# Optimization experiments

Hardware: AMD Instinct MI355X
Metric: run time of the kernel (lower is better)

Reference implementation:

```python
"""Hybrid bidirectional encoder trunk: DEPTH interleaved post-norm (DeepNorm) layers.

Layer i uses token mixer (i mod 2): 0 = chunked gMLP spatial gating, 1 = LongNet-style
dilated sliding-window attention with partial rotary. Every layer is followed by a dense
SwiGLU FFN and a gated per-layer input embedding.

The same parameter arrays are applied to two request groups:
  x_prompt (BATCH, SEQ, D_MODEL), p_prompt (DEPTH, BATCH, SEQ, 256) -> y_prompt (BATCH, SEQ, D_MODEL)
  x_sample (DEC_BATCH, DEC_SEQ, D_MODEL), p_sample (DEPTH, DEC_BATCH, DEC_SEQ, 256) -> y_sample
"""
import jax, jax.numpy as jnp
from jax import lax

D_MODEL = 2048
BATCH = 16
SEQ = 2048
DEPTH = 2
DEC_BATCH = 2
DEC_SEQ = 16384

N_MIXERS = 2
N_A_LAYERS = (DEPTH + 1) // 2
N_B_LAYERS = DEPTH // 2
CHUNK = 128
GMLP_WIDTH = D_MODEL
GMLP_GROUPS = 16
GMLP_GROUP_DIM = GMLP_WIDTH // GMLP_GROUPS
HEAD_DIM = 128
HEADS_PER_GROUP = 8
DILATION_PAIRS = ((128, 1), (512, 4), (2048, 16))
N_DIL_GROUPS = len(DILATION_PAIRS)
ATTN_WIDTH = HEADS_PER_GROUP * HEAD_DIM
ROT_DIM = HEAD_DIM // 4
ROPE_THETA = 500000.0
NEG_BIG = -1e30
D_FF = ((8 * D_MODEL + 3 * 256 - 1) // (3 * 256)) * 256
PLE_DIM = 256
DEEPNORM_ALPHA = (2.0 * DEPTH) ** 0.25
DEEPNORM_BETA = (8.0 * DEPTH) ** -0.25
LN_EPS = 1e-5


def layer_norm(x, g, b):
    xf = x.astype(jnp.float32)
    mu = jnp.mean(xf, axis=-1, keepdims=True)
    var = jnp.mean(jnp.square(xf - mu), axis=-1, keepdims=True)
    y = (xf - mu) * lax.rsqrt(var + LN_EPS)
    return (y * g.astype(jnp.float32) + b.astype(jnp.float32)).astype(x.dtype)


def rotary_partial(t, pos):
    half = ROT_DIM // 2
    inv_freq = ROPE_THETA ** (-jnp.arange(0, ROT_DIM, 2, dtype=jnp.float32) / ROT_DIM)
    ang = pos.astype(jnp.float32)[:, None] * inv_freq[None, :]
    cos = jnp.cos(ang)[None, :, None, :]
    sin = jnp.sin(ang)[None, :, None, :]
    tr = t[..., :ROT_DIM].astype(jnp.float32)
    t1, t2 = tr[..., :half], tr[..., half:]
    rot = jnp.concatenate([t1 * cos - t2 * sin, t1 * sin + t2 * cos], axis=-1)
    return jnp.concatenate([rot.astype(t.dtype), t[..., ROT_DIM:]], axis=-1)


def banded_attention(q, k, v, half):
    """Bidirectional banded attention |i - j| <= half on sequences of length L.
    q, k, v: (Bp, L, H, Dh). Returns normalised output (Bp, L, H, Dh) and lse (Bp, L, H)."""
    bp, L, H, dh = q.shape
    blk = 2 * half
    nb = -(-L // blk)
    lp = nb * blk
    qp = jnp.pad(q, ((0, 0), (0, lp - L), (0, 0), (0, 0))).reshape(bp, nb, blk, H, dh)
    pad_k = ((0, 0), (half, lp - L + half), (0, 0), (0, 0))
    kp = jnp.pad(k, pad_k).reshape(bp, nb + 1, blk, H, dh)
    vp = jnp.pad(v, pad_k).reshape(bp, nb + 1, blk, H, dh)
    kwin = jnp.concatenate([kp[:, :-1], kp[:, 1:]], axis=2)
    vwin = jnp.concatenate([vp[:, :-1], vp[:, 1:]], axis=2)
    s = jnp.einsum('bnqhd,bnkhd->bnhqk', qp.astype(jnp.float32), kwin.astype(jnp.float32))
    a = jnp.arange(blk)[:, None]
    c = jnp.arange(2 * blk)[None, :]
    rel = c - a
    band = (rel >= 0) & (rel <= 2 * half)
    j = jnp.arange(nb)[:, None, None] * blk + c[None] - half
    mask = band[None] & (j >= 0) & (j < L)
    s = jnp.where(mask[None, :, None], s, NEG_BIG)
    m = jnp.max(s, axis=-1, keepdims=True)
    p = jnp.exp(s - m)
    den = jnp.sum(p, axis=-1)
    o = jnp.einsum('bnhqk,bnkhd->bnqhd', p, vwin.astype(jnp.float32))
    o = o / jnp.transpose(den, (0, 1, 3, 2))[..., None]
    lse = jnp.transpose(m[..., 0] + jnp.log(den), (0, 1, 3, 2))
    o = o.reshape(bp, lp, H, dh)[:, :L]
    lse = lse.reshape(bp, lp, H)[:, :L]
    return o, lse


def dilated_group(q, k, v, dil, half):
    """Keys gathered by stride dil: residue classes p mod dil form subsequences on which
    query p attends p + m*dil for |m| <= half. q, k, v: (B, S, H, Dh)."""
    b, s, h, dh = q.shape
    L = s // dil

    def to_sub(t):
        return jnp.transpose(t.reshape(b, L, dil, h, dh), (0, 2, 1, 3, 4)).reshape(b * dil, L, h, dh)

    o, lse = banded_attention(to_sub(q), to_sub(k), to_sub(v), half)
    o = jnp.transpose(o.reshape(b, dil, L, h, dh), (0, 2, 1, 3, 4)).reshape(b, s, h, dh)
    lse = jnp.transpose(lse.reshape(b, dil, L, h), (0, 2, 1, 3)).reshape(b, s, h)
    return o, lse


def dilated_attention(x, w_qkv, w_o, pos):
    b, s, _ = x.shape
    qkv = (x @ w_qkv).reshape(b, s, N_DIL_GROUPS, 3, HEADS_PER_GROUP, HEAD_DIM)
    outs, lses = [], []
    for g, (window, dil) in enumerate(DILATION_PAIRS):
        q = rotary_partial(qkv[:, :, g, 0], pos) * (HEAD_DIM ** -0.5)
        k = rotary_partial(qkv[:, :, g, 1], pos)
        v = qkv[:, :, g, 2]
        o, lse = dilated_group(q, k, v, dil, window // (2 * dil))
        outs.append(o)
        lses.append(lse)
    wts = jax.nn.softmax(jnp.stack(lses, axis=0), axis=0)
    o = sum(wts[g][..., None] * outs[g] for g in range(N_DIL_GROUPS))
    return o.astype(x.dtype).reshape(b, s, ATTN_WIDTH) @ w_o


def chunked_gmlp(x, w_in, ln_g, ln_b, w_s, b_s, w_o):
    b, s, _ = x.shape
    h = jax.nn.gelu(x @ w_in, approximate=False)
    u, v = jnp.split(h, 2, axis=-1)
    v = layer_norm(v, ln_g, ln_b).reshape(b, s // CHUNK, CHUNK, GMLP_GROUPS, GMLP_GROUP_DIM)
    v = jnp.einsum('gpq,bnqgc->bnpgc', w_s, v) + jnp.transpose(b_s)[:, :, None]
    return (u * v.reshape(b, s, GMLP_WIDTH)) @ w_o


def swiglu(x, w_gu, w_down):
    g, u = jnp.split(x @ w_gu, 2, axis=-1)
    return (jax.nn.silu(g) * u) @ w_down


def trunk(x, p, w_in_a, ln_v_g, ln_v_b, w_s_a, b_s_a, w_o_a, w_qkv_b, w_o_b,
          ln_mix_g, ln_mix_b, w_ffn_gu, w_ffn_down, ln_ffn_g, ln_ffn_b,
          w_ple_gate, w_ple_proj):
    pos = jnp.arange(x.shape[1], dtype=jnp.float32)
    for i in range(DEPTH):
        j = i // N_MIXERS
        if i % N_MIXERS == 0:
            mix = chunked_gmlp(x, w_in_a[j], ln_v_g[j], ln_v_b[j], w_s_a[j], b_s_a[j], w_o_a[j])
        else:
            mix = dilated_attention(x, w_qkv_b[j], w_o_b[j], pos)
        x = layer_norm(DEEPNORM_ALPHA * x + mix, ln_mix_g[i], ln_mix_b[i])
        x = layer_norm(DEEPNORM_ALPHA * x + swiglu(x, w_ffn_gu[i], w_ffn_down[i]), ln_ffn_g[i], ln_ffn_b[i])
        x = x + jax.nn.sigmoid(x @ w_ple_gate[i]) * (p[i] @ w_ple_proj[i])
    return x


def setup_inputs(seed: int = 0) -> dict:
    key = jax.random.key(seed)
    ks = jax.random.split(key, 24)
    f32 = jnp.float32

    def nrm(k, shape, scale):
        return jax.random.normal(k, shape, f32) * scale

    return {
        "x_prompt": nrm(ks[0], (BATCH, SEQ, D_MODEL), 1.0),
        "x_sample": nrm(ks[1], (DEC_BATCH, DEC_SEQ, D_MODEL), 1.0),
        "p_prompt": nrm(ks[2], (DEPTH, BATCH, SEQ, PLE_DIM), 1.0),
        "p_sample": nrm(ks[3], (DEPTH, DEC_BATCH, DEC_SEQ, PLE_DIM), 1.0),
        "w_in_a": nrm(ks[4], (N_A_LAYERS, D_MODEL, 2 * GMLP_WIDTH), D_MODEL ** -0.5),
        "ln_v_g": 1.0 + nrm(ks[5], (N_A_LAYERS, GMLP_WIDTH), 0.02),
        "ln_v_b": nrm(ks[6], (N_A_LAYERS, GMLP_WIDTH), 0.02),
        "w_s_a": nrm(ks[7], (N_A_LAYERS, GMLP_GROUPS, CHUNK, CHUNK), CHUNK ** -0.5),
        "b_s_a": 1.0 + nrm(ks[8], (N_A_LAYERS, GMLP_GROUPS, CHUNK), 0.01),
        "w_o_a": nrm(ks[9], (N_A_LAYERS, GMLP_WIDTH, D_MODEL), DEEPNORM_BETA * GMLP_WIDTH ** -0.5),
        "w_qkv_b": nrm(ks[10], (N_B_LAYERS, D_MODEL, N_DIL_GROUPS * 3 * ATTN_WIDTH), D_MODEL ** -0.5),
        "w_o_b": nrm(ks[11], (N_B_LAYERS, ATTN_WIDTH, D_MODEL), DEEPNORM_BETA * ATTN_WIDTH ** -0.5),
        "ln_mix_g": 1.0 + nrm(ks[12], (DEPTH, D_MODEL), 0.02),
        "ln_mix_b": nrm(ks[13], (DEPTH, D_MODEL), 0.02),
        "w_ffn_gu": nrm(ks[14], (DEPTH, D_MODEL, 2 * D_FF), D_MODEL ** -0.5),
        "w_ffn_down": nrm(ks[15], (DEPTH, D_FF, D_MODEL), DEEPNORM_BETA * D_FF ** -0.5),
        "ln_ffn_g": 1.0 + nrm(ks[16], (DEPTH, D_MODEL), 0.02),
        "ln_ffn_b": nrm(ks[17], (DEPTH, D_MODEL), 0.02),
        "w_ple_gate": nrm(ks[18], (DEPTH, D_MODEL, D_MODEL), D_MODEL ** -0.5),
        "w_ple_proj": nrm(ks[19], (DEPTH, PLE_DIM, D_MODEL), 0.5 * PLE_DIM ** -0.5),
    }


def reference(x_prompt, x_sample, p_prompt, p_sample, w_in_a, ln_v_g, ln_v_b, w_s_a, b_s_a,
              w_o_a, w_qkv_b, w_o_b, ln_mix_g, ln_mix_b, w_ffn_gu, w_ffn_down, ln_ffn_g,
              ln_ffn_b, w_ple_gate, w_ple_proj):
    y_prompt = trunk(x_prompt, p_prompt, w_in_a, ln_v_g, ln_v_b, w_s_a, b_s_a, w_o_a, w_qkv_b,
                     w_o_b, ln_mix_g, ln_mix_b, w_ffn_gu, w_ffn_down, ln_ffn_g, ln_ffn_b,
                     w_ple_gate, w_ple_proj)
    y_sample = trunk(x_sample, p_sample, w_in_a, ln_v_g, ln_v_b, w_s_a, b_s_a, w_o_a, w_qkv_b,
                     w_o_b, ln_mix_g, ln_mix_b, w_ffn_gu, w_ffn_down, ln_ffn_g, ln_ffn_b,
                     w_ple_gate, w_ple_proj)
    return (y_prompt, y_sample)
```

## Files before the change

### kernel.hip

```cpp
#include <hip/hip_runtime.h>
#include <cstdio>
#include <cstdint>
namespace pg8 {
#define PG8_LAS __attribute__((address_space(3)))
typedef unsigned short bf16_t;
typedef short bf16x8 __attribute__((ext_vector_type(8)));
typedef float f32x4 __attribute__((ext_vector_type(4)));
typedef unsigned u32x4 __attribute__((ext_vector_type(4)));
constexpr int BM = 256, BK = 64, HALF = 128, HTB = HALF * BK * 2  , STAGE_BYTES = 8 * HTB, NXCD = 8, WGM = 8;

__host__ __device__ __forceinline__ int lds_byte(int r, int c) { const int st = (r >> 4) * 2 + (c >> 5), rr = r & 15, cc = c & 31, ob = rr * 64 + cc * 2; return st * 1024 + (ob ^ (((ob >> 9) & 1) << 5)); }
__host__ __device__ __forceinline__ void stage_rc(int b, int& R, int& C) { const int st = b / 1024, sb = b % 1024, swz = sb ^ (((sb >> 9) & 1) << 5); R = (st >> 1) * 16 + swz / 64; C = (st & 1) * 32 + (swz % 64) / 2; }
__host__ __device__ __forceinline__ int perm32(int rho) { const int n = rho >> 4, i = rho & 15; return 8 * (i >> 2) + 4 * n + (i & 3); }

struct Unit { int pm, pn; };
struct Gemm { const bf16_t* A; const bf16_t* Bt; int M, N, K, wid0; };

struct StaticOrder {
    int nM, nN, nwg, G, c;
    __host__ __device__ void init(int M, int N, int G_, int c_) { nM = M / BM; nN = N / BM; nwg = nM * nN; G = G_; c = c_; }
    __host__ __device__ bool next(int i, Unit& u) const {
        const long L = (long)i * G + c; if (L >= nwg) return false;
        int wgid = (int)L; { const int q = nwg / NXCD, r = nwg % NXCD, xcd = wgid % NXCD, off = wgid / NXCD; wgid = (xcd < r ? xcd * (q + 1) : r * (q + 1) + (xcd - r) * q) + off; }
        const int nig = WGM * nN, gid = wgid / nig, fm = gid * WGM, gsz = (nM - fm) < WGM ? (nM - fm) : WGM;
// ... 222 lines not shown
                        const f32x4 y0 = x0 * alpha + acc[ai][bj][m][0], y1 = x1 * alpha + acc[ai][bj][m][1];
                        u32x4 w; PG8_PACK8(w, y0, y1); *(u32x4*)(yb + off) = w;
                        PG8_ROWSUM(s[m], q[m], y0); PG8_ROWSUM(s[m], q[m], y1); }
                }
                asm volatile("" ::: "memory");
            }
#pragma unroll
            for (int m = 0; m < 4; ++m) { float ss = s[m], qq = q[m]; ss += shx(ss, 16, ln_); qq += shx(qq, 16, ln_); ss += shx(ss, 32, ln_); qq += shx(qq, 32, ln_);
                if (fq == 0) P[(ai * HALF + wr * 64 + m * 16 + fr) * 4 + wc] = (f32x2){ss, qq}; }
        }
        partials_to_st(st, u, xl, wid0);
    }
};
struct EpiGU {
    static constexpr bool PERM = true, AFTER_DRAIN = false;
    const float* st; const float* cs; const float* bw; bf16_t* H; PG8_LAS unsigned char* xl; float eps; int wid0;
    __device__ __forceinline__ void operator()(const f32x4 (&acc)[2][2][4][2], const Unit& u, int, int, int, int) const {
        const LaneId L_ = lane_id(wid0); const int wr = L_.wr, wc = L_.wc, fr = L_.fr, fq = L_.fq;
        stab_from_partials(st, u.pm, xl, eps, wid0);
        const PG8_LAS f32x2* S = (const PG8_LAS f32x2*)(xl + (STAB_OFF - RING_BYTES));
        const int row0 = u.pm * BM + wr * 64 + fr, col0 = u.pn * BM + wc * 32 + 8 * fq, hcol0 = u.pn * HALF + wc * 32 + 8 * fq;
        f32x4 csv[2][2], bwv[2][2];
#pragma unroll
        for (int bj = 0; bj < 2; ++bj)
#pragma unroll
            for (int n = 0; n < 2; ++n) { csv[bj][n] = *(const f32x4*)(cs + col0 + bj * HALF + 4 * n); bwv[bj][n] = *(const f32x4*)(bw + col0 + bj * HALF + 4 * n); }
#pragma unroll
        for (int ai = 0; ai < 2; ++ai)
#pragma unroll
            for (int m = 0; m < 4; ++m) {
                const int rl = ai * HALF + wr * 64 + m * 16 + fr; const f32x2 sr = S[rl];
                f32x4 h[2];
#pragma unroll
                for (int n = 0; n < 2; ++n) {
                    const f32x4 g = (acc[ai][0][m][n] - csv[0][n] * sr.x) * sr.y + bwv[0][n];
                    const f32x4 uu = (acc[ai][1][m][n] - csv[1][n] * sr.x) * sr.y + bwv[1][n];
#pragma unroll
                    for (int j = 0; j < 4; ++j) h[n][j] = g[j] * __builtin_amdgcn_rcpf(1.0f + __builtin_amdgcn_exp2f(-1.4426950408889634f * g[j])) * uu[j];
                }
                u32x4 w; w.x = cvt_pk16(h[0][0], h[0][1]); w.y = cvt_pk16(h[0][2], h[0][3]); w.z = cvt_pk16(h[1][0], h[1][1]); w.w = cvt_pk16(h[1][2], h[1][3]);
                *(u32x4*)(H + (size_t)(row0 + ai * HALF + m * 16) * FF + hcol0) = w;
            }
    }
};
struct EpiY2 {
    static constexpr bool PERM = true, AFTER_DRAIN = false;
    const bf16_t* y1b; bf16_t* yb; const float* st1; float* st2; const float* lng; const float* lnb; PG8_LAS unsigned char* xl; float alpha, eps; int wid0;
    __device__ __forceinline__ void operator()(const f32x4 (&acc)[2][2][4][2], const Unit& u, int, int, int, int) const {
        const LaneId L_ = lane_id(wid0); const int wr = L_.wr, wc = L_.wc, fr = L_.fr, fq = L_.fq;
        const int row0 = u.pm * BM + wr * 64 + fr, col0 = u.pn * BM + wc * 32 + 8 * fq, ln_ = fr + 16 * fq;
        u32x4 aw[4];
#pragma unroll
        for (int m = 0; m < 4; ++m) aw[m] = *(const u32x4*)(y1b + (size_t)(row0 + m * 16) * D + col0);
        stab_from_partials(st1, u.pm, xl, eps, wid0);
        const PG8_LAS f32x2* S = (const PG8_LAS f32x2*)(xl + (STAB_OFF - RING_BYTES));
        PG8_LAS f32x2* P = (PG8_LAS f32x2*)(xl + (PTAB_OFF - RING_BYTES));
#pragma unroll
        for (int ai = 0; ai < 2; ++ai) {
            float s[4] = {0.f, 0.f, 0.f, 0.f}, q[4] = {0.f, 0.f, 0.f, 0.f}; f32x2 sr[4];
#pragma unroll
            for (int m = 0; m < 4; ++m) sr[m] = S[ai * HALF + wr * 64 + m * 16 + fr];
#pragma unroll
            for (int bj = 0; bj < 2; ++bj) {
                f32x4 gv[2], bv[2];
#pragma unroll
                for (int n = 0; n < 2; ++n) { gv[n] = *(const f32x4*)(lng + col0 + bj * HALF + 4 * n); bv[n] = *(const f32x4*)(lnb + col0 + bj * HALF + 4 * n); }
                if (ai + bj > 0) {
#pragma unroll
                    for (int m = 0; m < 4; ++m) aw[m] = *(const u32x4*)(y1b + (size_t)(row0 + ai * HALF + m * 16) * D + col0 + bj * HALF);
                }
#pragma unroll
                for (int m = 0; m < 4; ++m) { const size_t off = (size_t)(row0 + ai * HALF + m * 16) * D + col0 + bj * HALF;
                    f32x4 a0, a1; PG8_UNPACK8(aw[m], a0, a1);
                    const f32x4 x0 = ((a0 - sr[m].x) * sr[m].y) * gv[0] + bv[0], x1 = ((a1 - sr[m].x) * sr[m].y) * gv[1] + bv[1];
                    const f32x4 y0 = x0 * alpha + acc[ai][bj][m][0], y1 = x1 * alpha + acc[ai][bj][m][1];
                    u32x4 w; PG8_PACK8(w, y0, y1); *(u32x4*)(yb + off) = w;
                    PG8_ROWSUM(s[m], q[m], y0); PG8_ROWSUM(s[m], q[m], y1); }
                asm volatile("" ::: "memory");
            }
#pragma unroll
            for (int m = 0; m < 4; ++m) { float ss = s[m], qq = q[m]; ss += shx(ss, 16, ln_); qq += shx(qq, 16, ln_); ss += shx(ss, 32, ln_); qq += shx(qq, 32, ln_);
                if (fq == 0) P[(ai * HALF + wr * 64 + m * 16 + fr) * 4 + wc] = (f32x2){ss, qq}; }
        }
        partials_to_st(st2, u, xl, wid0);
    }
};
struct EpiPLE {
    static constexpr bool PERM = true, AFTER_DRAIN = false;
    const bf16_t* y2b; float* out32; bf16_t* xb; const bf16_t* pp; const float* st2; const float* lng; const float* lnb; const float* cs; const float* bw; PG8_LAS unsigned char* xl; float eps; int wid0;
    __device__ __forceinline__ void operator()(const f32x4 (&acc)[2][2][4][2], const Unit& u, int, int, int, int) const {
        const LaneId L_ = lane_id(wid0); const int wr = L_.wr, wc = L_.wc, fr = L_.fr, fq = L_.fq;
        const int row0 = u.pm * BM + wr * 64 + fr, col0 = u.pn * BM + wc * 32 + 8 * fq;
        u32x4 aw[4], pw[4];
#pragma unroll
        for (int m = 0; m < 4; ++m) { const size_t off = (size_t)(row0 + m * 16) * D + col0; aw[m] = *(const u32x4*)(y2b + off); pw[m] = *(const u32x4*)(pp + off); }
        stab_from_partials(st2, u.pm, xl, eps, wid0);
        const PG8_LAS f32x2* S = (const PG8_LAS f32x2*)(xl + (STAB_OFF - RING_BYTES));
#pragma unroll
        for (int bj = 0; bj < 2; ++bj) {
            f32x4 gv[2], bv[2], csv[2], bwv[2];
#pragma unroll
            for (int n = 0; n < 2; ++n) { const int c = col0 + bj * HALF + 4 * n; gv[n] = *(const f32x4*)(lng + c); bv[n] = *(const f32x4*)(lnb + c); csv[n] = *(const f32x4*)(cs + c); bwv[n] = *(const f32x4*)(bw + c); }
#pragma unroll
            for (int ai = 0; ai < 2; ++ai) {
                if (bj + ai > 0) {
#pragma unroll
                    for (int m = 0; m < 4; ++m) { const size_t off = (size_t)(row0 + ai * HALF + m * 16) * D + col0 + bj * HALF; aw[m] = *(const u32x4*)(y2b + off); pw[m] = *(const u32x4*)(pp + off); }
                }
#pragma unroll
                for (int m = 0; m < 4; ++m) {
                    const int rl = ai * HALF + wr * 64 + m * 16 + fr; const size_t off = (size_t)(row0 + ai * HALF + m * 16) * D + col0 + bj * HALF; const f32x2 sr = S[rl];
// ... 27 lines not shown
    const unsigned ldsw = (unsigned)wid * 1024u;
    const int aoff = lds_byte(wr * 64 + fr, fq * 8), boff = lds_byte(wc * 32 + fr, fq * 8);
#define PG8_SA(b, h) (((b) * 2 + (h)) * HTB)
#define PG8_SB(b, h) ((4 + (b) * 2 + (h)) * HTB)
#define PG8_STAGE(bufoff, gbase, voff) do { _Pragma("unroll") for (int _i = 0; _i < 2; ++_i) \
        __builtin_amdgcn_global_load_lds((const unsigned*)((const char*)(gbase) + (voff)[_i]), (PG8_LAS unsigned*)(lds + (bufoff) + ldsw + _i * 8192), 16, 0, 0); } while (0)
#define PG8_LDA(dst, b, h) do { _Pragma("unroll") for (int m = 0; m < 4; ++m) _Pragma("unroll") for (int k = 0; k < 2; ++k) dst[m][k] = *(const PG8_LAS bf16x8*)(lds + PG8_SA(b, h) + aoff + m * 2048 + k * 1024); } while (0)
#define PG8_LDB(dst, b, h) do { _Pragma("unroll") for (int n = 0; n < 2; ++n) _Pragma("unroll") for (int k = 0; k < 2; ++k) dst[n][k] = *(const PG8_LAS bf16x8*)(lds + PG8_SB(b, h) + boff + n * 2048 + k * 1024); } while (0)
#define PG8_MMA(ai, bj, At, Bt) do { __builtin_amdgcn_s_setprio(1); _Pragma("unroll") for (int m = 0; m < 4; ++m) _Pragma("unroll") for (int n = 0; n < 2; ++n) _Pragma("unroll") for (int k = 0; k < 2; ++k) \
        acc[ai][bj][m][n] = PG8_MFMA16(Bt[n][k], At[m][k], acc[ai][bj][m][n]); __builtin_amdgcn_s_setprio(0); } while (0)
#define PG8_WAIT_V(n) asm volatile("s_waitcnt vmcnt(" #n ")" ::: "memory")
#define PG8_WAIT_L(n) asm volatile("s_waitcnt lgkmcnt(" #n ")" ::: "memory")
#define PG8_BAR __builtin_amdgcn_s_barrier()
#define PG8_SCHED __builtin_amdgcn_sched_barrier(0)
    Unit cur, nxt; int ui = 0;
    if (!S.next(0, cur)) return;
    f32x4 acc[2][2][4][2];
#pragma unroll
    for (int a = 0; a < 2; ++a)
#pragma unroll
        for (int b = 0; b < 2; ++b)
#pragma unroll
            for (int m = 0; m < 4; ++m)
#pragma unroll
                for (int n = 0; n < 2; ++n) acc[a][b][m][n] = (f32x4){0.f, 0.f, 0.f, 0.f};
    bf16x8 At[4][2], B0[2][2], B1[2][2];
    const char* cA = (const char*)g.A + (size_t)cur.pm * tstep; const char* cB = (const char*)g.Bt + (size_t)cur.pn * tstep;
    S.a_ready(cur);
    if constexpr (SP2) {
        PG8_STAGE(PG8_SB(0, 0), cB, voffB); PG8_STAGE(PG8_SB(0, 1), cB + hstep, voffB); PG8_STAGE(PG8_SA(0, 0), cA, voffA); PG8_STAGE(PG8_SA(0, 1), cA + hstep, voffA);
        if (wr == 1) PG8_BAR;
        PG8_WAIT_V(2); PG8_BAR;
        PG8_STAGE(PG8_SB(1, 0), cB + kstep, voffB); PG8_STAGE(PG8_SA(1, 0), cA + kstep, voffA); PG8_STAGE(PG8_SB(1, 1), cB + hstep + kstep, voffB);
        PG8_WAIT_V(6); PG8_BAR;
    } else {
        PG8_STAGE(PG8_SB(0, 0), cB, voffB); PG8_STAGE(PG8_SA(0, 0), cA, voffA); PG8_STAGE(PG8_SB(0, 1), cB + hstep, voffB); PG8_STAGE(PG8_SA(0, 1), cA + hstep, voffA);
        if (wr == 1) PG8_BAR;
        PG8_WAIT_V(4); PG8_BAR;
        PG8_STAGE(PG8_SB(1, 0), cB + kstep, voffB); PG8_STAGE(PG8_SA(1, 0), cA + kstep, voffA); PG8_STAGE(PG8_SB(1, 1), cB + hstep + kstep, voffB);
        PG8_WAIT_V(6); PG8_BAR;
// ... 33 lines not shown
            PG8_BAR; PG8_WAIT_L(0); PG8_MMA(1, 0, At, B0); PG8_BAR; PG8_SCHED;
            PG8_STAGE(PG8_SB(1, 1), b3 + hstep, voffB);
            PG8_WAIT_V(6); PG8_BAR; PG8_MMA(1, 1, At, B1); PG8_BAR;
            }
        }
        if constexpr (ALIGN_EPI) { if (wr == 0) PG8_BAR; }
        if constexpr (!Epi::AFTER_DRAIN) { E(acc, cur, wr, wc, fr, fq); S.done(cur); }
        if (!has_next) break;
#pragma unroll
        for (int a = 0; a < 2; ++a)
#pragma unroll
            for (int b = 0; b < 2; ++b)
#pragma unroll
                for (int m = 0; m < 4; ++m)
#pragma unroll
                    for (int n = 0; n < 2; ++n) acc[a][b][m][n] = (f32x4){0.f, 0.f, 0.f, 0.f};
        cur = nxt; cA = nA; cB = nB; ++ui;
        if constexpr (ALIGN_EPI) { if (wr == 1) PG8_BAR; }
    }
    PG8_WAIT_V(0);
    if constexpr (!ALIGN_EPI) { if (wr == 0) PG8_BAR; }
    PG8_BAR;
    if constexpr (Epi::AFTER_DRAIN) { E.fused(acc, cur, wr, wc, fr, fq, lds, wid, lane); S.done(cur); }
#undef PG8_SA
#undef PG8_SB
#undef PG8_STAGE
#undef PG8_LDA
#undef PG8_LDB
#undef PG8_MMA
#undef PG8_WAIT_V
#undef PG8_WAIT_L
// ... 241 lines not shown
                acc[ct] = c4;
            }
#pragma unroll
            for (int ct = 0; ct < 8; ++ct) {
                const int c = g * 128 + 16 * ct + 4 * kq;
                const v2u uw = *(const GAS v2u*)(H + (row0 + p) * HW + c);
                const float o0 = (acc[ct][0] + bias) * bf_lo(uw.x), o1 = (acc[ct][1] + bias) * bf_hi(uw.x), o2 = (acc[ct][2] + bias) * bf_lo(uw.y), o3 = (acc[ct][3] + bias) * bf_hi(uw.y);
                v2u ow; ow.x = pk2(o0, o1); ow.y = pk2(o2, o3);
                *(GAS v2u*)(GATED + (row0 + p) * D + c) = ow;
            }
        }
        WG_BAR();
    }
}

__device__ __forceinline__ void attn_phase(LAS unsigned char* lds, bf16* QKV, float* LSE, int S, int G, bool dry, int wid0) {
    const int tid = opaque_tid(wid0), lane = tid & 63, wave = tid >> 6, iq = lane & 15, kq = lane >> 4;
    LAS unsigned char* Kimg = lds; LAS unsigned char* Vimg = lds + 65536;
    const int tps = S >> 7;
#pragma unroll 1
    for (int u = blockIdx.x; u < 3 * 8 * (MG / 128); u += G) {
        const int g = u / (8 * (MG / 128)), rem = u - g * (8 * (MG / 128)), h = rem & 7, ts = rem >> 3;
        const int ldil = 2 * g, dil = 1 << ldil;
        const int b = ts / tps, wslot = ts - b * tps;
        const int L = S >> ldil, tpr = L >> 7;
        const int r = wslot / tpr, it = wslot - r * tpr, i0 = it * 128;
        const size_t tok0 = (size_t)b * S + r;
        bf16* Qb = QKV + g * 3072 + h * 128; const bf16* Kb = Qb + 1024; const bf16* Vb = Qb + 2048;
#pragma unroll
        for (int n = 0; n < 8; ++n) {
            const int id = tid + 512 * n, kl = id >> 4, ch = id & 15, j = i0 - 64 + kl;
            v4u kv = (v4u){0u, 0u, 0u, 0u}, vv = (v4u){0u, 0u, 0u, 0u};
            if (j >= 0 && j < L) { const size_t off = (tok0 + (size_t)j * dil) * NQKV + ch * 8; kv = *(const GAS v4u*)(Kb + off); vv = *(const GAS v4u*)(Vb + off); }
            *(LAS v4u*)(Kimg + off_b(kl, ch)) = kv; *(LAS v4u*)(Vimg + off_b(kl, ch)) = vv;
        }
        const int qi = i0 + 16 * wave + iq; const size_t qtok = tok0 + (size_t)qi * dil;
        bf16x8 qf[4];
#pragma unroll
        for (int s = 0; s < 4; ++s) qf[s] = *(const GAS bf16x8*)(Qb + qtok * NQKV + 32 * s + 8 * kq);
        WG_BAR();
        f32x4 st[9];
#pragma unroll
        for (int T = 0; T < 9; ++T) {
            f32x4 c4 = (f32x4){0.f, 0.f, 0.f, 0.f};
#pragma unroll
            for (int s = 0; s < 4; ++s) { const bf16x8 kf = *(const LAS bf16x8*)(Kimg + off_b(16 * wave + 16 * T + iq, 4 * s + kq)); c4 = PG8_MFMA16(kf, qf[s], c4); }
            st[T] = c4;
        }
        float mx = -3.0e38f;
#pragma unroll
        for (int T = 0; T < 9; ++T)
#pragma unroll
            for (int e = 0; e < 4; ++e) { const int kr = 16 * T + 4 * kq + e - iq, j = i0 + 16 * wave - 64 + 16 * T + 4 * kq + e;
                const bool ok = (kr >= 0) && (kr <= 128) && (j >= 0) && (j < L); st[T][e] = ok ? st[T][e] : -1.0e30f; mx = fmaxf(mx, st[T][e]); }
        mx = fmaxf(mx, shx(mx, 16, lane)); mx = fmaxf(mx, shx(mx, 32, lane));
// ... 16 lines not shown
        for (int c = 0; c < 8; ++c) {
            f32x4 o4 = (f32x4){0.f, 0.f, 0.f, 0.f};
#pragma unroll
            for (int s2 = 0; s2 < 5; ++s2) {
                unsigned r0 = 16 * wave + 32 * s2 + 4 * kq + qq, r1 = r0 + 16; r1 = r1 > 255u ? 255u : r1;
                const s16x4 lo = tr_read(Vimg + off_b(r0, 2 * c + (pp >> 1)) + 8 * (pp & 1));
                const s16x4 hi = tr_read(Vimg + off_b(r1, 2 * c + (pp >> 1)) + 8 * (pp & 1));
                const bf16x8 vf = __builtin_shufflevector(lo, hi, 0, 1, 2, 3, 4, 5, 6, 7);
                o4 = PG8_MFMA16(vf, pf[s2], o4);
            }
            v2u ow; ow.x = pk2(o4[0] * inv, o4[1] * inv); ow.y = pk2(o4[2] * inv, o4[3] * inv);
            if (!dry) *(GAS v2u*)(Qb + qtok * NQKV + 16 * c + 4 * kq) = ow;
        }
        if (kq == 0 && !dry) LSE[(qtok * 3 + g) * 8 + h] = (mx + __builtin_amdgcn_logf(den)) * LN2;
        WG_BAR();
    }
}
__device__ __forceinline__ void combine_phase(const bf16* QKV, const float* LSE, bf16* ATT, int G, int wid0) {
    const size_t gt = (size_t)blockIdx.x * 512 + opaque_tid(wid0), nthr = (size_t)G * 512;
    for (size_t i = gt; i < (size_t)MG * 128; i += nthr) {
        const size_t t = i >> 7; const int ch = (int)(i & 127), h = ch >> 4;
        const float l0 = LSE[(t * 3 + 0) * 8 + h], l1 = LSE[(t * 3 + 1) * 8 + h], l2 = LSE[(t * 3 + 2) * 8 + h];
        const float m = fmaxf(l0, fmaxf(l1, l2));
        float w0 = fast_exp2((l0 - m) * 1.4426950408889634f), w1 = fast_exp2((l1 - m) * 1.4426950408889634f), w2 = fast_exp2((l2 - m) * 1.4426950408889634f);
        const float inv = 1.0f / (w0 + w1 + w2); w0 *= inv; w1 *= inv; w2 *= inv;
        const v4u a = *(const GAS v4u*)(QKV + t * NQKV + ch * 8), b = *(const GAS v4u*)(QKV + t * NQKV + 3072 + ch * 8), c = *(const GAS v4u*)(QKV + t * NQKV + 6144 + ch * 8);
        v4u o;
        o.x = pk2(w0 * bf_lo(a.x) + w1 * bf_lo(b.x) + w2 * bf_lo(c.x), w0 * bf_hi(a.x) + w1 * bf_hi(b.x) + w2 * bf_hi(c.x));
        o.y = pk2(w0 * bf_lo(a.y) + w1 * bf_lo(b.y) + w2 * bf_lo(c.y), w0 * bf_hi(a.y) + w1 * bf_hi(b.y) + w2 * bf_hi(c.y));
        o.z = pk2(w0 * bf_lo(a.z) + w1 * bf_lo(b.z) + w2 * bf_lo(c.z), w0 * bf_hi(a.z) + w1 * bf_hi(b.z) + w2 * bf_hi(c.z));
        o.w = pk2(w0 * bf_lo(a.w) + w1 * bf_lo(b.w) + w2 * bf_lo(c.w), w0 * bf_hi(a.w) + w1 * bf_hi(b.w) + w2 * bf_hi(c.w));
        *(GAS v4u*)(ATT + t * AW + ch * 8) = o;
    }
}

#ifndef MK_PER_PHASE
#define MK_PER_PHASE 0
#endif
constexpr int N_PHASES = 1 + 2 * (1 + 2 + 4 + 3 + 4);
#ifndef PROBE_SITE
#define PROBE_SITE 0
#endif
#define REPS(site, cond) ((PROBE_SITE == (site) && (cond)) ? 2 : 1)

__global__ void __launch_bounds__(NWAVES * 64, 2) trunk_fwd(Args args) {
    extern __shared__ __attribute__((aligned(16))) unsigned char lds_raw[];
    LAS unsigned char* lds = (LAS unsigned char*)lds_raw;
    LAS unsigned char* xl = lds + RING_BYTES;
    const int G = gridDim.x;
    const int wid0 = __builtin_amdgcn_readfirstlane((int)threadIdx.x >> 6);
    for (int u = threadIdx.x; u < (LDS_BYTES - RING_BYTES) / 4; u += NWAVES * 64) ((LAS unsigned*)(lds + RING_BYTES))[u] = 0u;
    __syncthreads();
    const int lo = args.ph_lo, hi = args.ph_hi;
    XcdBarrier bar; bar.wid0 = wid0; bar.bar = (unsigned*)(arg_ws() + WS_CTL); bar.x = 0; bar.st = (volatile LAS unsigned*)(lds + MISC_OFF) + 8;
    if (hi - lo > 1) { bar = xcd_barrier_post((unsigned*)(arg_ws() + WS_CTL), (volatile LAS unsigned*)(lds + MISC_OFF) + 8); bar.wid0 = wid0; }
    int pc = 0;
#define RUN_PH (pc >= lo && pc < hi)
#define SEAM() do { if (pc >= lo && pc + 1 < hi) { XcdBarrier b2_ = bar; asm volatile("" : "+s"(b2_.bar), "+s"(b2_.x)); b2_.bar = (unsigned*)(GAS unsigned*)b2_.bar; xcd_barrier(b2_); } ++pc; } while (0)
#define WSP(T, off) ((T*)(arg_ws() + (off)))
#define BIGP(T, off) ((T*)(arg_ws() + WS_BIG + (off)))
#define XOUT(grp) (arg_out() + (size_t)(grp) * MG * D)
#define VECP() ((const float*)(arg_ws() + WS_VEC))
#define PH_LOCALS int grp_ = grp, layer_ = layer; asm volatile("" : "+s"(grp_), "+s"(layer_)); const int S_ = grp_ == 0 ? 2048 : 16384; (void)layer_; (void)S_

    if (RUN_PH) { _Pragma("unroll 1") for (int rep = 0; rep < REPS(1, true); ++rep) prologue_phase(lds, G, wid0); }
    SEAM();
#pragma unroll 1
    for (int grp = 0; grp < 2; ++grp) {
        if (RUN_PH) { int grp_ = grp; asm volatile("" : "+s"(grp_)); _Pragma("unroll 1") for (int rep = 0; rep < REPS(2, grp_ == 0); ++rep)
            conv_bf16(arg_in(grp_), WSP(bf16, WS_XB), (size_t)MG * D / 8, (size_t)blockIdx.x * 512 + opaque_tid(wid0), (size_t)G * 512);
            if (grp_ == 0) finalize_vecs(G, wid0);
        }
        SEAM();
#pragma unroll 1
        for (int layer = 0; layer < 2; ++layer) {
            if (layer == 0) {
                if (RUN_PH) { PH_LOCALS; _Pragma("unroll 1") for (int rep = 0; rep < REPS(3, grp_ == 0); ++rep) {
                    pg8::Gemm g{WSP(bf16, WS_XB), WSP(const bf16, WS_W_IN), MG, HW, D, wid0}; pg8::StaticOrder So; So.init(MG, HW, G, (int)blockIdx.x);
                    pg8::EpiPlain<1> E{BIGP(bf16, BIG_H), HW, wid0};
                    pg8::gemm_phase<pg8::EpiPlain<1>, pg8::StaticOrder, true, true>(lds, g, So, E);
                } }
                SEAM();
                if (RUN_PH) { PH_LOCALS; _Pragma("unroll 1") for (int rep = 0; rep < REPS(4, grp_ == 0); ++rep) sgu_phase(lds, BIGP(const bf16, BIG_H), BIGP(bf16, BIG_GATED), WSP(const bf16, WS_W_S), arg_in(8), arg_in(5), arg_in(6), G, wid0); }
                SEAM();
            } else {
                if (RUN_PH) { PH_LOCALS; _Pragma("unroll 1") for (int rep = 0; rep < REPS(5, grp_ == 0); ++rep) {
                    pg8::Gemm g{WSP(bf16, WS_XB), WSP(const bf16, WS_W_QKV), MG, NQKV, D, wid0}; pg8::StaticOrder So; So.init(MG, NQKV, G, (int)blockIdx.x);
                    pg8::EpiQKV E{BIGP(bf16, BIG_QKV), WSP(const float, WS_ROT), S_ - 1, QSCALE, wid0};
                    pg8::gemm_phase<pg8::EpiQKV, pg8::StaticOrder, true, true>(lds, g, So, E);
                } }
                SEAM();
                if (RUN_PH) { PH_LOCALS; _Pragma("unroll 1") for (int rep = REPS(6, grp_ == 0) - 1; rep >= 0; --rep) attn_phase(lds, BIGP(bf16, BIG_QKV), BIGP(float, BIG_LSE), S_, G, rep != 0, wid0); }
                SEAM();
                if (RUN_PH) { PH_LOCALS; _Pragma("unroll 1") for (int rep = 0; rep < REPS(7, grp_ == 0); ++rep) combine_phase(BIGP(const bf16, BIG_QKV), BIGP(const float, BIG_LSE), BIGP(bf16, BIG_ATT), G, wid0); }
                SEAM();
            }
            if (RUN_PH) { PH_LOCALS; _Pragma("unroll 1") for (int rep = 0; rep < REPS(8, grp_ == 0 && layer_ == 0); ++rep) {
                conv_bf16(arg_in(2 + grp_) + (size_t)layer_ * MG * PLE, BIGP(bf16, BIG_PB), (size_t)MG * PLE / 8, (size_t)blockIdx.x * 512 + opaque_tid(wid0), (size_t)G * 512);
                pg8::Gemm g{layer_ == 0 ? BIGP(const bf16, BIG_GATED) : BIGP(const bf16, BIG_ATT), layer_ == 0 ? WSP(const bf16, WS_W_OA) : WSP(const bf16, WS_W_OB), MG, D, layer_ == 0 ? D : AW, wid0};
                pg8::StaticOrder So; So.init(MG, D, G, (int)blockIdx.x);
                pg8::EpiY1 E{layer_ == 0 ? arg_in(grp_) : (const float*)nullptr, WSP(const bf16, WS_XB), WSP(bf16, WS_XB), WSP(float, WS_ST1), xl, ALPHA, wid0};
                pg8::gemm_phase<pg8::EpiY1, pg8::StaticOrder, true, true>(lds, g, So, E);
            } }
            SEAM();
            if (RUN_PH) { PH_LOCALS; _Pragma("unroll 1") for (int rep = 0; rep < REPS(9, grp_ == 0 && layer_ == 0); ++rep) {
                { pg8::Gemm g{BIGP(const bf16, BIG_PB), WSP(const bf16, WS_W_PJ + layer_ * W_PJ_STRIDE), MG, D, PLE, wid0}; pg8::StaticOrder So; So.init(MG, D, G, (int)blockIdx.x);
                  pg8::EpiPlain<0> E{BIGP(bf16, BIG_PP), D, wid0};
                  pg8::gemm_phase<pg8::EpiPlain<0>, pg8::StaticOrder, true, true>(lds, g, So, E); }
                { pg8::Gemm g{WSP(const bf16, WS_XB), WSP(const bf16, WS_W_GU + layer_ * W_GU_STRIDE), MG, NGU, D, wid0}; pg8::StaticOrder So; So.init(MG, NGU, G, (int)blockIdx.x);
                  pg8::EpiGU E{WSP(const float, WS_ST1), VECP() + VEC_GU + layer_ * VEC_GU_L, VECP() + VEC_GU + layer_ * VEC_GU_L + NGU, BIGP(bf16, BIG_HB), xl, LN_EPS, wid0};
                  pg8::gemm_phase<pg8::EpiGU, pg8::StaticOrder, true, true>(lds, g, So, E); }
            } }
            SEAM();
            if (RUN_PH) { PH_LOCALS; _Pragma("unroll 1") for (int rep = 0; rep < REPS(10, grp_ == 0 && layer_ == 0); ++rep) {
                pg8::Gemm g{BIGP(const bf16, BIG_HB), WSP(const bf16, WS_W_DN + layer_ * W_DN_STRIDE), MG, D, FF, wid0}; pg8::StaticOrder So; So.init(MG, D, G, (int)blockIdx.x);
                pg8::EpiY2 E{WSP(const bf16, WS_XB), BIGP(bf16, BIG_XB2), WSP(const float, WS_ST1), WSP(float, WS_ST2), arg_in(12) + layer_ * D, arg_in(13) + layer_ * D, xl, ALPHA, LN_EPS, wid0};
                pg8::gemm_phase<pg8::EpiY2, pg8::StaticOrder, true, true>(lds, g, So, E);
            } }
            SEAM();
            if (RUN_PH) { PH_LOCALS; _Pragma("unroll 1") for (int rep = 0; rep < REPS(11, grp_ == 0 && layer_ == 0); ++rep) {
                pg8::Gemm g{BIGP(const bf16, BIG_XB2), WSP(const bf16, WS_W_GT + layer_ * W_GT_STRIDE), MG, D, D, wid0}; pg8::StaticOrder So; So.init(MG, D, G, (int)blockIdx.x);
                pg8::EpiPLE E{BIGP(const bf16, BIG_XB2), layer_ == 0 ? (float*)nullptr : XOUT(grp_), WSP(bf16, WS_XB), BIGP(const bf16, BIG_PP), WSP(const float, WS_ST2), arg_in(16) + layer_ * D, arg_in(17) + layer_ * D,
                              VECP() + VEC_GT + layer_ * VEC_GT_L, VECP() + VEC_GT + layer_ * VEC_GT_L + D, xl, LN_EPS, wid0};
                pg8::gemm_phase<pg8::EpiPLE, pg8::StaticOrder, true, true>(lds, g, So, E);
            } }
            SEAM();
        }
    }
#undef RUN_PH
// ... 31 lines not shown
```

Measured before the change: 14.25 ms.

## Prefetch attention K/V, cache LN stats per row tile, restructure epilogue loads

Attention units now load the next unit's K/V tiles into registers before computing the current one, so global loads overlap with compute at the cost of extra register pressure. The GU, Y2 and PLE epilogues skip recomputing layer-norm statistics when consecutive tiles share a row block. The Y2 epilogue double-buffers residual loads and hoists gamma/beta loads. The first input conversion moves into the prologue phase, removing one grid-wide seam, and opaque zeros and K values are added to steer the compiler. A PROBE_SITE duplicate of the down-projection phase is also added, but it is compiled out by default.

```diff
diff --git a/kernel.hip b/kernel.hip
--- a/kernel.hip
+++ b/kernel.hip
@@ -260,10 +260,10 @@
 };
 struct EpiGU {
     static constexpr bool PERM = true, AFTER_DRAIN = false;
-    const float* st; const float* cs; const float* bw; bf16_t* H; PG8_LAS unsigned char* xl; float eps; int wid0;
+    const float* st; const float* cs; const float* bw; bf16_t* H; PG8_LAS unsigned char* xl; float eps; int wid0; mutable int last_pm = -1;
     __device__ __forceinline__ void operator()(const f32x4 (&acc)[2][2][4][2], const Unit& u, int, int, int, int) const {
         const LaneId L_ = lane_id(wid0); const int wr = L_.wr, wc = L_.wc, fr = L_.fr, fq = L_.fq;
-        stab_from_partials(st, u.pm, xl, eps, wid0);
+        if (u.pm != last_pm) { stab_from_partials(st, u.pm, xl, eps, wid0); last_pm = u.pm; }
         const PG8_LAS f32x2* S = (const PG8_LAS f32x2*)(xl + (STAB_OFF - RING_BYTES));
         const int row0 = u.pm * BM + wr * 64 + fr, col0 = u.pn * BM + wc * 32 + 8 * fq, hcol0 = u.pn * HALF + wc * 32 + 8 * fq;
         f32x4 csv[2][2], bwv[2][2];
@@ -291,16 +291,21 @@
 };
 struct EpiY2 {
     static constexpr bool PERM = true, AFTER_DRAIN = false;
-    const bf16_t* y1b; bf16_t* yb; const float* st1; float* st2; const float* lng; const float* lnb; PG8_LAS unsigned char* xl; float alpha, eps; int wid0;
+    const bf16_t* y1b; bf16_t* yb; const float* st1; float* st2; const float* lng; const float* lnb; PG8_LAS unsigned char* xl; float alpha, eps; int wid0; mutable int last_pm = -1;
     __device__ __forceinline__ void operator()(const f32x4 (&acc)[2][2][4][2], const Unit& u, int, int, int, int) const {
         const LaneId L_ = lane_id(wid0); const int wr = L_.wr, wc = L_.wc, fr = L_.fr, fq = L_.fq;
         const int row0 = u.pm * BM + wr * 64 + fr, col0 = u.pn * BM + wc * 32 + 8 * fq, ln_ = fr + 16 * fq;
-        u32x4 aw[4];
-#pragma unroll
-        for (int m = 0; m < 4; ++m) aw[m] = *(const u32x4*)(y1b + (size_t)(row0 + m * 16) * D + col0);
-        stab_from_partials(st1, u.pm, xl, eps, wid0);
+        u32x4 aw[2][4];
+#define PG8_Y2_LOAD(buf, k) do { _Pragma("unroll") for (int m = 0; m < 4; ++m) aw[buf][m] = *(const u32x4*)(y1b + (size_t)(row0 + ((k) >> 1) * HALF + m * 16) * D + col0 + ((k) & 1) * HALF); } while (0)
+        PG8_Y2_LOAD(0, 0); PG8_Y2_LOAD(1, 1);
+        if (u.pm != last_pm) { stab_from_partials(st1, u.pm, xl, eps, wid0); last_pm = u.pm; }
         const PG8_LAS f32x2* S = (const PG8_LAS f32x2*)(xl + (STAB_OFF - RING_BYTES));
         PG8_LAS f32x2* P = (PG8_LAS f32x2*)(xl + (PTAB_OFF - RING_BYTES));
+        f32x4 gv[2][2], bv[2][2];
+#pragma unroll
+        for (int bj = 0; bj < 2; ++bj)
+#pragma unroll
+            for (int n = 0; n < 2; ++n) { gv[bj][n] = *(const f32x4*)(lng + col0 + bj * HALF + 4 * n); bv[bj][n] = *(const f32x4*)(lnb + col0 + bj * HALF + 4 * n); }
 #pragma unroll
         for (int ai = 0; ai < 2; ++ai) {
             float s[4] = {0.f, 0.f, 0.f, 0.f}, q[4] = {0.f, 0.f, 0.f, 0.f}; f32x2 sr[4];
@@ -308,39 +313,34 @@
             for (int m = 0; m < 4; ++m) sr[m] = S[ai * HALF + wr * 64 + m * 16 + fr];
 #pragma unroll
             for (int bj = 0; bj < 2; ++bj) {
-                f32x4 gv[2], bv[2];
-#pragma unroll
-                for (int n = 0; n < 2; ++n) { gv[n] = *(const f32x4*)(lng + col0 + bj * HALF + 4 * n); bv[n] = *(const f32x4*)(lnb + col0 + bj * HALF + 4 * n); }
-                if (ai + bj > 0) {
-#pragma unroll
-                    for (int m = 0; m < 4; ++m) aw[m] = *(const u32x4*)(y1b + (size_t)(row0 + ai * HALF + m * 16) * D + col0 + bj * HALF);
-                }
+                const int k = ai * 2 + bj, buf = k & 1;
 #pragma unroll
                 for (int m = 0; m < 4; ++m) { const size_t off = (size_t)(row0 + ai * HALF + m * 16) * D + col0 + bj * HALF;
-                    f32x4 a0, a1; PG8_UNPACK8(aw[m], a0, a1);
-                    const f32x4 x0 = ((a0 - sr[m].x) * sr[m].y) * gv[0] + bv[0], x1 = ((a1 - sr[m].x) * sr[m].y) * gv[1] + bv[1];
+                    f32x4 a0, a1; PG8_UNPACK8(aw[buf][m], a0, a1);
+                    const f32x4 x0 = ((a0 - sr[m].x) * sr[m].y) * gv[bj][0] + bv[bj][0], x1 = ((a1 - sr[m].x) * sr[m].y) * gv[bj][1] + bv[bj][1];
                     const f32x4 y0 = x0 * alpha + acc[ai][bj][m][0], y1 = x1 * alpha + acc[ai][bj][m][1];
                     u32x4 w; PG8_PACK8(w, y0, y1); *(u32x4*)(yb + off) = w;
                     PG8_ROWSUM(s[m], q[m], y0); PG8_ROWSUM(s[m], q[m], y1); }
-                asm volatile("" ::: "memory");
+                if (k < 2) PG8_Y2_LOAD(buf, k + 2);
             }
 #pragma unroll
             for (int m = 0; m < 4; ++m) { float ss = s[m], qq = q[m]; ss += shx(ss, 16, ln_); qq += shx(qq, 16, ln_); ss += shx(ss, 32, ln_); qq += shx(qq, 32, ln_);
                 if (fq == 0) P[(ai * HALF + wr * 64 + m * 16 + fr) * 4 + wc] = (f32x2){ss, qq}; }
         }
+#undef PG8_Y2_LOAD
         partials_to_st(st2, u, xl, wid0);
     }
 };
 struct EpiPLE {
     static constexpr bool PERM = true, AFTER_DRAIN = false;
-    const bf16_t* y2b; float* out32; bf16_t* xb; const bf16_t* pp; const float* st2; const float* lng; const float* lnb; const float* cs; const float* bw; PG8_LAS unsigned char* xl; float eps; int wid0;
+    const bf16_t* y2b; float* out32; bf16_t* xb; const bf16_t* pp; const float* st2; const float* lng; const float* lnb; const float* cs; const float* bw; PG8_LAS unsigned char* xl; float eps; int wid0; mutable int last_pm = -1;
     __device__ __forceinline__ void operator()(const f32x4 (&acc)[2][2][4][2], const Unit& u, int, int, int, int) const {
         const LaneId L_ = lane_id(wid0); const int wr = L_.wr, wc = L_.wc, fr = L_.fr, fq = L_.fq;
         const int row0 = u.pm * BM + wr * 64 + fr, col0 = u.pn * BM + wc * 32 + 8 * fq;
         u32x4 aw[4], pw[4];
 #pragma unroll
         for (int m = 0; m < 4; ++m) { const size_t off = (size_t)(row0 + m * 16) * D + col0; aw[m] = *(const u32x4*)(y2b + off); pw[m] = *(const u32x4*)(pp + off); }
-        stab_from_partials(st2, u.pm, xl, eps, wid0);
+        if (u.pm != last_pm) { stab_from_partials(st2, u.pm, xl, eps, wid0); last_pm = u.pm; }
         const PG8_LAS f32x2* S = (const PG8_LAS f32x2*)(xl + (STAB_OFF - RING_BYTES));
 #pragma unroll
         for (int bj = 0; bj < 2; ++bj) {
@@ -398,6 +398,7 @@
 #define PG8_BAR __builtin_amdgcn_s_barrier()
 #define PG8_SCHED __builtin_amdgcn_sched_barrier(0)
     Unit cur, nxt; int ui = 0;
+    float z0_ = 0.f; asm volatile("" : "+v"(z0_));
     if (!S.next(0, cur)) return;
     f32x4 acc[2][2][4][2];
 #pragma unroll
@@ -407,7 +408,7 @@
 #pragma unroll
             for (int m = 0; m < 4; ++m)
 #pragma unroll
-                for (int n = 0; n < 2; ++n) acc[a][b][m][n] = (f32x4){0.f, 0.f, 0.f, 0.f};
+                for (int n = 0; n < 2; ++n) acc[a][b][m][n] = (f32x4){z0_, z0_, z0_, z0_};
     bf16x8 At[4][2], B0[2][2], B1[2][2];
     const char* cA = (const char*)g.A + (size_t)cur.pm * tstep; const char* cB = (const char*)g.Bt + (size_t)cur.pn * tstep;
     S.a_ready(cur);
@@ -471,7 +472,7 @@
 #pragma unroll
                 for (int m = 0; m < 4; ++m)
 #pragma unroll
-                    for (int n = 0; n < 2; ++n) acc[a][b][m][n] = (f32x4){0.f, 0.f, 0.f, 0.f};
+                    for (int n = 0; n < 2; ++n) acc[a][b][m][n] = (f32x4){z0_, z0_, z0_, z0_};
         cur = nxt; cA = nA; cB = nB; ++ui;
         if constexpr (ALIGN_EPI) { if (wr == 1) PG8_BAR; }
     }
@@ -743,31 +744,43 @@
     }
 }
 
+struct AttnUnit { int g, h, dil, L, i0; size_t tok0; };
+__device__ __forceinline__ AttnUnit attn_decode(int u, int S) {
+    AttnUnit A; const int tps = S >> 7;
+    A.g = u / (8 * (MG / 128)); const int rem = u - A.g * (8 * (MG / 128)); A.h = rem & 7; const int ts = rem >> 3;
+    const int ldil = 2 * A.g; A.dil = 1 << ldil;
+    const int b = ts / tps, wslot = ts - b * tps;
+    A.L = S >> ldil; const int tpr = A.L >> 7;
+    const int r = wslot / tpr, it = wslot - r * tpr; A.i0 = it * 128;
+    A.tok0 = (size_t)b * S + r;
+    return A;
+}
+#define ATTN_KV_LOAD(A_) do { const bf16* Kb_ = QKV + (A_).g * 3072 + (A_).h * 128 + 1024; const bf16* Vb_ = Kb_ + 1024; \
+    _Pragma("unroll") for (int n = 0; n < 8; ++n) { const int id = tid + 512 * n, kl = id >> 4, ch = id & 15, j = (A_).i0 - 64 + kl; \
+        kreg[n] = (v4u){zz_, zz_, zz_, zz_}; vreg[n] = (v4u){zz_, zz_, zz_, zz_}; \
+        if (j >= 0 && j < (A_).L) { const size_t off = ((A_).tok0 + (size_t)j * (A_).dil) * NQKV + ch * 8; kreg[n] = *(const GAS v4u*)(Kb_ + off); vreg[n] = *(const GAS v4u*)(Vb_ + off); } } } while (0)
 __device__ __forceinline__ void attn_phase(LAS unsigned char* lds, bf16* QKV, float* LSE, int S, int G, bool dry, int wid0) {
     const int tid = opaque_tid(wid0), lane = tid & 63, wave = tid >> 6, iq = lane & 15, kq = lane >> 4;
     LAS unsigned char* Kimg = lds; LAS unsigned char* Vimg = lds + 65536;
-    const int tps = S >> 7;
+    constexpr int NU = 3 * 8 * (MG / 128);
+    v4u kreg[8], vreg[8];
+    unsigned zz_ = 0u; asm volatile("" : "+v"(zz_));
+    int u = blockIdx.x;
+    if (u < NU) { const AttnUnit A0 = attn_decode(u, S); ATTN_KV_LOAD(A0); }
 #pragma unroll 1
-    for (int u = blockIdx.x; u < 3 * 8 * (MG / 128); u += G) {
-        const int g = u / (8 * (MG / 128)), rem = u - g * (8 * (MG / 128)), h = rem & 7, ts = rem >> 3;
-        const int ldil = 2 * g, dil = 1 << ldil;
-        const int b = ts / tps, wslot = ts - b * tps;
-        const int L = S >> ldil, tpr = L >> 7;
-        const int r = wslot / tpr, it = wslot - r * tpr, i0 = it * 128;
-        const size_t tok0 = (size_t)b * S + r;
-        bf16* Qb = QKV + g * 3072 + h * 128; const bf16* Kb = Qb + 1024; const bf16* Vb = Qb + 2048;
-#pragma unroll
-        for (int n = 0; n < 8; ++n) {
-            const int id = tid + 512 * n, kl = id >> 4, ch = id & 15, j = i0 - 64 + kl;
-            v4u kv = (v4u){0u, 0u, 0u, 0u}, vv = (v4u){0u, 0u, 0u, 0u};
-            if (j >= 0 && j < L) { const size_t off = (tok0 + (size_t)j * dil) * NQKV + ch * 8; kv = *(const GAS v4u*)(Kb + off); vv = *(const GAS v4u*)(Vb + off); }
-            *(LAS v4u*)(Kimg + off_b(kl, ch)) = kv; *(LAS v4u*)(Vimg + off_b(kl, ch)) = vv;
-        }
+    while (u < NU) {
+        const AttnUnit A = attn_decode(u, S);
+        const int g = A.g, h = A.h, dil = A.dil, L = A.L, i0 = A.i0; const size_t tok0 = A.tok0;
+        bf16* Qb = QKV + g * 3072 + h * 128;
+#pragma unroll
+        for (int n = 0; n < 8; ++n) { const int id = tid + 512 * n, kl = id >> 4, ch = id & 15; *(LAS v4u*)(Kimg + off_b(kl, ch)) = kreg[n]; *(LAS v4u*)(Vimg + off_b(kl, ch)) = vreg[n]; }
         const int qi = i0 + 16 * wave + iq; const size_t qtok = tok0 + (size_t)qi * dil;
         bf16x8 qf[4];
 #pragma unroll
         for (int s = 0; s < 4; ++s) qf[s] = *(const GAS bf16x8*)(Qb + qtok * NQKV + 32 * s + 8 * kq);
         WG_BAR();
+        const int un = u + G;
+        if (un < NU) { const AttnUnit An = attn_decode(un, S); ATTN_KV_LOAD(An); }
         f32x4 st[9];
 #pragma unroll
         for (int T = 0; T < 9; ++T) {
@@ -814,8 +827,10 @@
         }
         if (kq == 0 && !dry) LSE[(qtok * 3 + g) * 8 + h] = (mx + __builtin_amdgcn_logf(den)) * LN2;
         WG_BAR();
-    }
-}
+        u = un;
+    }
+}
+#undef ATTN_KV_LOAD
 __device__ __forceinline__ void combine_phase(const bf16* QKV, const float* LSE, bf16* ATT, int G, int wid0) {
     const size_t gt = (size_t)blockIdx.x * 512 + opaque_tid(wid0), nthr = (size_t)G * 512;
     for (size_t i = gt; i < (size_t)MG * 128; i += nthr) {
@@ -837,7 +852,7 @@
 #ifndef MK_PER_PHASE
 #define MK_PER_PHASE 0
 #endif
-constexpr int N_PHASES = 1 + 2 * (1 + 2 + 4 + 3 + 4);
+constexpr int N_PHASES = 1 + (2 + 4 + 3 + 4) + 1 + (2 + 4 + 3 + 4);
 #ifndef PROBE_SITE
 #define PROBE_SITE 0
 #endif
@@ -863,19 +878,21 @@
 #define VECP() ((const float*)(arg_ws() + WS_VEC))
 #define PH_LOCALS int grp_ = grp, layer_ = layer; asm volatile("" : "+s"(grp_), "+s"(layer_)); const int S_ = grp_ == 0 ? 2048 : 16384; (void)layer_; (void)S_
 
-    if (RUN_PH) { _Pragma("unroll 1") for (int rep = 0; rep < REPS(1, true); ++rep) prologue_phase(lds, G, wid0); }
+    if (RUN_PH) { _Pragma("unroll 1") for (int rep = 0; rep < REPS(1, true); ++rep) prologue_phase(lds, G, wid0);
+        conv_bf16(arg_in(0), WSP(bf16, WS_XB), (size_t)MG * D / 8, (size_t)blockIdx.x * 512 + opaque_tid(wid0), (size_t)G * 512); }
     SEAM();
 #pragma unroll 1
     for (int grp = 0; grp < 2; ++grp) {
-        if (RUN_PH) { int grp_ = grp; asm volatile("" : "+s"(grp_)); _Pragma("unroll 1") for (int rep = 0; rep < REPS(2, grp_ == 0); ++rep)
-            conv_bf16(arg_in(grp_), WSP(bf16, WS_XB), (size_t)MG * D / 8, (size_t)blockIdx.x * 512 + opaque_tid(wid0), (size_t)G * 512);
-            if (grp_ == 0) finalize_vecs(G, wid0);
-        }
-        SEAM();
+        if (grp == 1) {
+            if (RUN_PH) { _Pragma("unroll 1") for (int rep = 0; rep < REPS(2, true); ++rep)
+                conv_bf16(arg_in(1), WSP(bf16, WS_XB), (size_t)MG * D / 8, (size_t)blockIdx.x * 512 + opaque_tid(wid0), (size_t)G * 512); }
+            SEAM();
+        }
 #pragma unroll 1
         for (int layer = 0; layer < 2; ++layer) {
             if (layer == 0) {
-                if (RUN_PH) { PH_LOCALS; _Pragma("unroll 1") for (int rep = 0; rep < REPS(3, grp_ == 0); ++rep) {
+                if (RUN_PH) { PH_LOCALS; if (grp_ == 0) finalize_vecs(G, wid0);
+                    _Pragma("unroll 1") for (int rep = 0; rep < REPS(3, grp_ == 0); ++rep) {
                     pg8::Gemm g{WSP(bf16, WS_XB), WSP(const bf16, WS_W_IN), MG, HW, D, wid0}; pg8::StaticOrder So; So.init(MG, HW, G, (int)blockIdx.x);
                     pg8::EpiPlain<1> E{BIGP(bf16, BIG_H), HW, wid0};
                     pg8::gemm_phase<pg8::EpiPlain<1>, pg8::StaticOrder, true, true>(lds, g, So, E);
@@ -904,7 +921,8 @@
             } }
             SEAM();
             if (RUN_PH) { PH_LOCALS; _Pragma("unroll 1") for (int rep = 0; rep < REPS(9, grp_ == 0 && layer_ == 0); ++rep) {
-                { pg8::Gemm g{BIGP(const bf16, BIG_PB), WSP(const bf16, WS_W_PJ + layer_ * W_PJ_STRIDE), MG, D, PLE, wid0}; pg8::StaticOrder So; So.init(MG, D, G, (int)blockIdx.x);
+                { int kple = PLE; asm volatile("" : "+s"(kple));
+                  pg8::Gemm g{BIGP(const bf16, BIG_PB), WSP(const bf16, WS_W_PJ + layer_ * W_PJ_STRIDE), MG, D, kple, wid0}; pg8::StaticOrder So; So.init(MG, D, G, (int)blockIdx.x);
                   pg8::EpiPlain<0> E{BIGP(bf16, BIG_PP), D, wid0};
                   pg8::gemm_phase<pg8::EpiPlain<0>, pg8::StaticOrder, true, true>(lds, g, So, E); }
                 { pg8::Gemm g{WSP(const bf16, WS_XB), WSP(const bf16, WS_W_GU + layer_ * W_GU_STRIDE), MG, NGU, D, wid0}; pg8::StaticOrder So; So.init(MG, NGU, G, (int)blockIdx.x);
@@ -912,7 +930,12 @@
                   pg8::gemm_phase<pg8::EpiGU, pg8::StaticOrder, true, true>(lds, g, So, E); }
             } }
             SEAM();
-            if (RUN_PH) { PH_LOCALS; _Pragma("unroll 1") for (int rep = 0; rep < REPS(10, grp_ == 0 && layer_ == 0); ++rep) {
+            if (PROBE_SITE == 10 && RUN_PH) { PH_LOCALS; if (grp_ == 0 && layer_ == 0) {
+                pg8::Gemm g{BIGP(const bf16, BIG_HB), WSP(const bf16, WS_W_DN + layer_ * W_DN_STRIDE), MG, D, FF, wid0}; pg8::StaticOrder So; So.init(MG, D, G, (int)blockIdx.x);
+                pg8::EpiY2 E{WSP(const bf16, WS_XB), BIGP(bf16, BIG_XB2), WSP(const float, WS_ST1), WSP(float, WS_ST2), arg_in(12) + layer_ * D, arg_in(13) + layer_ * D, xl, ALPHA, LN_EPS, wid0};
+                pg8::gemm_phase<pg8::EpiY2, pg8::StaticOrder, true, true>(lds, g, So, E);
+            } }
+            if (RUN_PH) { PH_LOCALS; {
                 pg8::Gemm g{BIGP(const bf16, BIG_HB), WSP(const bf16, WS_W_DN + layer_ * W_DN_STRIDE), MG, D, FF, wid0}; pg8::StaticOrder So; So.init(MG, D, G, (int)blockIdx.x);
                 pg8::EpiY2 E{WSP(const bf16, WS_XB), BIGP(bf16, BIG_XB2), WSP(const float, WS_ST1), WSP(float, WS_ST2), arg_in(12) + layer_ * D, arg_in(13) + layer_ * D, xl, ALPHA, LN_EPS, wid0};
                 pg8::gemm_phase<pg8::EpiY2, pg8::StaticOrder, true, true>(lds, g, So, E);
```

New measurement: 14.18 ms. Within noise of the previous version (-0.5%).
